# Optimization experiments

Hardware: AMD Instinct MI355X
Metric: run time of the kernel (lower is better)

Reference implementation:

```python
"""Hybrid autoregressive decoder trunk with four interleaved token mixers.

Layer i uses token mixer (i mod 4) alone and is followed by a dense squared-ReLU MLP:
  0: chunked spatial-gating MLP (gMLP style, causal 128x128 position mixing per channel group)
  1: short gated convolution (LFM2 style, B * conv3(C * h))
  2: multi-scale causal pooling (PoolFormer style, windows 2/4/8/16 per channel group)
  3: DSA sparse attention (lightning indexer -> top-k -> gathered MLA-style latent MQA attention)
Pre-RMSNorm before every sub-layer, plain residual adds, final RMSNorm. NoPE.

Inputs: x (BATCH, SEQ, D_MODEL) float32 plus per-layer weights (leading dim = number of
layers of that mixer type). Output: (BATCH, SEQ, D_MODEL).
"""
import jax, jax.numpy as jnp
from jax import lax

D_MODEL = 1024
BATCH = 16
SEQ = 4096
DEPTH = 4

N_MIXERS = 4
EPS = 1e-6
D_FF = 4 * D_MODEL

A_CHUNK = 128
A_GROUPS = 8
A_WIDTH = D_MODEL
A_GDIM = A_WIDTH // A_GROUPS

B_WIDTH = D_MODEL
B_KSIZE = 3

C_WINDOWS = (2, 4, 8, 16)
C_GROUPS = len(C_WINDOWS)
C_GDIM = D_MODEL // C_GROUPS

D_HEADS = 16
D_LAT = 128
D_VDIM = D_MODEL // D_HEADS
D_IDX_HEADS = 8
D_IDX_DIM = 64
D_TOPK_MAX = 256
D_QBLOCK = 128
D_SPLITS = (D_HEADS * D_LAT,
            D_HEADS * D_LAT + D_LAT,
            D_HEADS * D_LAT + D_LAT + D_IDX_HEADS * D_IDX_DIM,
            D_HEADS * D_LAT + D_LAT + D_IDX_HEADS * D_IDX_DIM + D_IDX_DIM)
D_IN_COLS = D_SPLITS[-1] + D_IDX_HEADS


def _type_counts():
    return [sum(1 for i in range(DEPTH) if i % N_MIXERS == m) for m in range(N_MIXERS)]


def rmsnorm(x, g):
    xf = x.astype(jnp.float32)
    y = xf * lax.rsqrt(jnp.mean(xf * xf, axis=-1, keepdims=True) + EPS)
    return (y * g.astype(jnp.float32)).astype(x.dtype)


def mixer_chunked_sgu(h, w_in, v_g, w_s, b_s, w_out):
    bsz, L, _ = h.shape
    z = jax.nn.gelu(h @ w_in)
    u, v = jnp.split(z, 2, axis=-1)
    v = rmsnorm(v, v_g)
    n = L // A_CHUNK
    v = v.reshape(bsz, n, A_CHUNK, A_GROUPS, A_GDIM)
    causal = jnp.tril(jnp.ones((A_CHUNK, A_CHUNK), dtype=bool))
    ws = jnp.where(causal[None], w_s, jnp.zeros_like(w_s)).astype(v.dtype)
    s = jnp.einsum('gts,bnsgc->bntgc', ws, v) + b_s.T.astype(v.dtype)[None, None, :, :, None]
    s = s.reshape(bsz, L, A_WIDTH)
    return (u * s) @ w_out


def mixer_short_conv(h, w_in, conv_w, w_out):
    bg, cg, hv = jnp.split(h @ w_in, 3, axis=-1)
    z = cg * hv
    y = lax.conv_general_dilated(z, conv_w.astype(z.dtype), window_strides=(1,),
                                 padding=[(B_KSIZE - 1, 0)],
                                 dimension_numbers=('NWC', 'WIO', 'NWC'),
                                 feature_group_count=B_WIDTH)
    return (bg * y) @ w_out


def mixer_multiscale_pool(h, w_in, w_grp, scale):
    bsz, L, _ = h.shape
    z = h @ w_in
    zf = z.astype(jnp.float32).reshape(bsz, L, C_GROUPS, C_GDIM)
    cs = jnp.cumsum(zf, axis=1)
    cs = jnp.concatenate([jnp.zeros_like(cs[:, :1]), cs], axis=1)
    t = jnp.arange(L)
    pooled = []
    for g, w in enumerate(C_WINDOWS):
        lo = jnp.maximum(t + 1 - w, 0)
        seg = cs[:, 1:, g] - cs[:, lo, g]
        cnt = (t + 1 - lo).astype(jnp.float32)
        pooled.append(seg / cnt[None, :, None])
    pooled = jnp.stack(pooled, axis=2) - zf
    y = jnp.einsum('blgc,gcd->blgd', pooled.astype(z.dtype), w_grp)
    return y.reshape(bsz, L, D_MODEL) * scale


def mixer_dsa(h, w_in, kv_g, w_uv, w_out):
    bsz, L, _ = h.shape
    topk = min(D_TOPK_MAX, L // 4)
    q, c, qi, ki, wi = jnp.split(h @ w_in, list(D_SPLITS), axis=-1)
    q = q.reshape(bsz, L, D_HEADS, D_LAT)
    c = rmsnorm(c, kv_g)
    qi = qi.reshape(bsz, L, D_IDX_HEADS, D_IDX_DIM)
    wi = wi * (D_IDX_HEADS ** -0.5 * D_IDX_DIM ** -0.5)
    n_blk = L // D_QBLOCK
    key_pos = jnp.arange(L)

    def to_blocks(a):
        return a.reshape(bsz, n_blk, D_QBLOCK, *a.shape[2:]).swapaxes(0, 1)

    def block(args):
        qb, qib, wib, blk = args
        qpos = blk * D_QBLOCK + jnp.arange(D_QBLOCK)
        logits = jnp.einsum('bthd,bsd->bths', qib, ki)
        score = jnp.einsum('bths,bth->bts', jax.nn.relu(logits).astype(jnp.float32),
                           wib.astype(jnp.float32))
        causal = key_pos[None, :] <= qpos[:, None]
        score = jnp.where(causal[None], score, -jnp.inf)
        _, idx = lax.top_k(score, topk)
        kv_sel = jax.vmap(lambda cb, ib: cb[ib])(c, idx)
        valid = idx <= qpos[None, :, None]
        att = jnp.einsum('bthd,btkd->bthk', qb, kv_sel).astype(jnp.float32) * (D_LAT ** -0.5)
        att = jnp.where(valid[:, :, None, :], att, -jnp.inf)
        p = jax.nn.softmax(att, axis=-1).astype(c.dtype)
        return jnp.einsum('bthk,btkd->bthd', p, kv_sel)

    o = lax.map(block, (to_blocks(q), to_blocks(qi), to_blocks(wi), jnp.arange(n_blk)))
    o = o.swapaxes(0, 1).reshape(bsz, L, D_HEADS, D_LAT)
    o = jnp.einsum('blhc,hcv->blhv', o, w_uv).reshape(bsz, L, D_HEADS * D_VDIM)
    return o @ w_out


def channel_mlp(h, w1, w2):
    a = jax.nn.relu(h @ w1)
    return (a * a) @ w2


def setup_inputs(seed: int = 0) -> dict:
    key = jax.random.key(seed)
    ks = iter(jax.random.split(key, 32))
    nA, nB, nC, nD = _type_counts()
    f32 = jnp.float32

    def nrm(shape, scale):
        return jax.random.normal(next(ks), shape, f32) * scale

    def gain(shape):
        return 1.0 + 0.02 * jax.random.normal(next(ks), shape, f32)

    return {
        "x": jax.random.normal(next(ks), (BATCH, SEQ, D_MODEL), f32),
        "norm_mix_g": gain((DEPTH, D_MODEL)),
        "norm_mlp_g": gain((DEPTH, D_MODEL)),
        "final_g": gain((D_MODEL,)),
        "a_w_in": nrm((nA, D_MODEL, 2 * A_WIDTH), D_MODEL ** -0.5),
        "a_v_g": gain((nA, A_WIDTH)),
        "a_w_s": nrm((nA, A_GROUPS, A_CHUNK, A_CHUNK), A_CHUNK ** -0.5),
        "a_b_s": gain((nA, A_GROUPS, A_CHUNK)),
        "a_w_out": nrm((nA, A_WIDTH, D_MODEL), A_WIDTH ** -0.5),
        "b_w_in": nrm((nB, D_MODEL, 3 * B_WIDTH), D_MODEL ** -0.5),
        "b_conv_w": nrm((nB, B_KSIZE, 1, B_WIDTH), B_KSIZE ** -0.5),
        "b_w_out": nrm((nB, B_WIDTH, D_MODEL), B_WIDTH ** -0.5),
        "c_w_in": nrm((nC, D_MODEL, D_MODEL), D_MODEL ** -0.5),
        "c_w_grp": nrm((nC, C_GROUPS, C_GDIM, C_GDIM), C_GDIM ** -0.5),
        "c_scale": gain((nC, D_MODEL)),
        "d_w_in": nrm((nD, D_MODEL, D_IN_COLS), D_MODEL ** -0.5),
        "d_kv_g": gain((nD, D_LAT)),
        "d_w_uv": nrm((nD, D_HEADS, D_LAT, D_VDIM), D_LAT ** -0.5),
        "d_w_out": nrm((nD, D_HEADS * D_VDIM, D_MODEL), (D_HEADS * D_VDIM) ** -0.5),
        "mlp_w1": nrm((DEPTH, D_MODEL, D_FF), D_MODEL ** -0.5),
        "mlp_w2": nrm((DEPTH, D_FF, D_MODEL), D_FF ** -0.5),
    }


def reference(x, norm_mix_g, norm_mlp_g, final_g, a_w_in, a_v_g, a_w_s, a_b_s, a_w_out,
              b_w_in, b_conv_w, b_w_out, c_w_in, c_w_grp, c_scale,
              d_w_in, d_kv_g, d_w_uv, d_w_out, mlp_w1, mlp_w2):
    for i in range(DEPTH):
        m, j = i % N_MIXERS, i // N_MIXERS
        h = rmsnorm(x, norm_mix_g[i])
        if m == 0:
            y = mixer_chunked_sgu(h, a_w_in[j], a_v_g[j], a_w_s[j], a_b_s[j], a_w_out[j])
        elif m == 1:
            y = mixer_short_conv(h, b_w_in[j], b_conv_w[j], b_w_out[j])
        elif m == 2:
            y = mixer_multiscale_pool(h, c_w_in[j], c_w_grp[j], c_scale[j])
        else:
            y = mixer_dsa(h, d_w_in[j], d_kv_g[j], d_w_uv[j], d_w_out[j])
        x = x + y
        x = x + channel_mlp(rmsnorm(x, norm_mlp_g[i]), mlp_w1[i], mlp_w2[i])
    return rmsnorm(x, final_g)
```

## Files before the change

### kernel.hip

```cpp
#include <hip/hip_runtime.h>
#include <hip/hip_cooperative_groups.h>
#include <cstdio>
namespace cg = cooperative_groups;

#ifndef PROBE_DUP
#define PROBE_DUP 0
#endif
#ifndef PROBE_TOPK
#define PROBE_TOPK 0
#endif
#define LAS __attribute__((address_space(3)))
typedef unsigned short bf16_t;
typedef short bf16x8 __attribute__((ext_vector_type(8)));
typedef float f32x4 __attribute__((ext_vector_type(4)));
typedef float f32x2 __attribute__((ext_vector_type(2)));
typedef unsigned u32x4 __attribute__((ext_vector_type(4)));
typedef unsigned u32x2 __attribute__((ext_vector_type(2)));
typedef unsigned short u16x4 __attribute__((ext_vector_type(4)));

constexpr int MTOK = 65536, DM = 1024, SEQ = 4096;
constexpr size_t MiB = 1ull << 20;
constexpr size_t WS_XB = 0;
constexpr size_t WS_BIG = 128 * MiB;
constexpr size_t WS_CN = 640 * MiB;
constexpr size_t WS_IDX = 656 * MiB;
constexpr size_t WS_SS = 800 * MiB;
constexpr size_t WS_BAR = 688 * MiB;
constexpr size_t WS_W = 692 * MiB;
constexpr size_t W_A_IN = WS_W + 0 * MiB, W_A_OUT = WS_W + 4 * MiB, W_A_S = WS_W + 6 * MiB, W_B_IN = WS_W + 7 * MiB, W_B_OUT = WS_W + 13 * MiB,
                 W_C_IN = WS_W + 15 * MiB, W_C_GRP = WS_W + 17 * MiB, W_D_IN = WS_W + 18 * MiB, W_D_COMB = WS_W + 24 * MiB, W_1 = WS_W + 28 * MiB, W_2 = WS_W + 60 * MiB;
constexpr int DSA_LD = 2816;
constexpr int LDS_BYTES = 131072 + 1024;
constexpr int NPHASE = 23;

struct Params {
    const float *x, *norm_mix_g, *norm_mlp_g, *final_g, *a_w_in, *a_v_g, *a_w_s, *a_b_s, *a_w_out, *b_w_in, *b_conv_w, *b_w_out, *c_w_in, *c_w_grp, *c_scale,
        *d_w_in, *d_kv_g, *d_w_uv, *d_w_out, *mlp_w1, *mlp_w2;
    float* out; unsigned char* ws; int ph_lo, ph_hi;
};

__device__ __forceinline__ unsigned cvt_pk_bf16(float lo, float hi) { unsigned r; asm volatile("v_cvt_pk_bf16_f32 %0, %1, %2" : "=v"(r) : "v"(lo), "v"(hi)); return r; }
__device__ __forceinline__ int opaque_tid(int wv) { int l; asm volatile("v_mbcnt_lo_u32_b32 %0, -1, 0\n\tv_mbcnt_hi_u32_b32 %0, -1, %0" : "=v"(l)); return wv * 64 + l; }
__device__ __forceinline__ float bflo(unsigned w) { return __uint_as_float(w << 16); }
__device__ __forceinline__ float bfhi(unsigned w) { return __uint_as_float(w & 0xffff0000u); }
__device__ __forceinline__ float wave_sum(float v) {
#pragma unroll
    for (int o = 32; o; o >>= 1) v += __shfl_xor(v, o);
    return v;
}
__device__ __forceinline__ float sum16(const float* p) { const f32x4 a = *(const f32x4*)p, b = *(const f32x4*)(p + 4), c = *(const f32x4*)(p + 8), d = *(const f32x4*)(p + 12);
    return (((a[0] + a[1]) + (a[2] + a[3])) + ((b[0] + b[1]) + (b[2] + b[3]))) + (((c[0] + c[1]) + (c[2] + c[3])) + ((d[0] + d[1]) + (d[2] + d[3]))); }
__device__ __forceinline__ float xrow16_max(float x) {
    auto s = __builtin_amdgcn_permlane16_swap(__float_as_uint(x), __float_as_uint(x), false, false);
    x = fmaxf(__uint_as_float(s[0]), __uint_as_float(s[1]));
    auto t = __builtin_amdgcn_permlane32_swap(__float_as_uint(x), __float_as_uint(x), false, false);
    return fmaxf(__uint_as_float(t[0]), __uint_as_float(t[1]));
}
__device__ __forceinline__ float xrow16_sum(float x) {
    auto s = __builtin_amdgcn_permlane16_swap(__float_as_uint(x), __float_as_uint(x), false, false);
    x = __uint_as_float(s[0]) + __uint_as_float(s[1]);
    auto t = __builtin_amdgcn_permlane32_swap(__float_as_uint(x), __float_as_uint(x), false, false);
    return __uint_as_float(t[0]) + __uint_as_float(t[1]);
}
__device__ __forceinline__ unsigned off_b(unsigned row, unsigned ch) { return 256u * row + 16u * (ch ^ (((row & 3) << 2) | ((row >> 2) & 3))); }
__device__ __forceinline__ bf16x8 tr_read2(unsigned a0, unsigned a1) {
    u16x4 lo, hi;
// ... 178 lines not shown
            PG8_BAR; PG8_WAIT_L(0); PG8_MMA(1, 0, At, B0); PG8_BAR; PG8_SCHED;
            PG8_STAGE(PG8_SB(1, 1), b3 + hstepB, voffB);
            PG8_WAIT_V(6); PG8_BAR; PG8_MMA(1, 1, At, B1); PG8_BAR;
        }
        E(acc, cur, wr, wc, fr, fq);
        if (!has_next) break;
#pragma unroll
        for (int a = 0; a < 2; ++a)
#pragma unroll
            for (int b = 0; b < 2; ++b)
#pragma unroll
                for (int m = 0; m < 4; ++m)
#pragma unroll
                    for (int n = 0; n < 2; ++n) acc[a][b][m][n] = (f32x4){0.f, 0.f, 0.f, 0.f};
        cur = nxt; cA = nA; cB = nB; ++ui;
    }
    PG8_WAIT_V(0);
    if (wr == 0) PG8_BAR;
    PG8_BAR;
#undef PG8_SA
#undef PG8_SB
#undef PG8_STAGE
#undef PG8_LDA
#undef PG8_LDB
#undef PG8_MMA
#undef PG8_WAIT_V
#undef PG8_WAIT_L
#undef PG8_BAR
#undef PG8_SCHED
}
}

__device__ void transpose_convert(int gw, int nw, int lane, const float* W, int K, int N, int Npad, bf16_t* Wt, int ldt, const float* rowgain, const float* colgain) {
    const int kb_n = K / 8, units = kb_n * (Npad / 256);
    for (int u = gw; u < units; u += nw) {
        const int k0 = (u % kb_n) * 8, n = (u / kb_n) * 256 + 4 * lane;
        f32x4 v[8];
        if (n < N) {
#pragma unroll
            for (int i = 0; i < 8; ++i) v[i] = *(const f32x4*)(W + (size_t)(k0 + i) * N + n);
            if (rowgain) {
#pragma unroll
                for (int i = 0; i < 8; ++i) v[i] *= rowgain[k0 + i];
            }
            if (colgain) { const f32x4 cgv = *(const f32x4*)(colgain + n);
#pragma unroll
                for (int i = 0; i < 8; ++i) v[i] *= cgv; }
        } else {
#pragma unroll
            for (int i = 0; i < 8; ++i) v[i] = (f32x4){0.f, 0.f, 0.f, 0.f};
        }
#pragma unroll
        for (int j = 0; j < 4; ++j) {
            u32x4 w; w.x = cvt_pk_bf16(v[0][j], v[1][j]); w.y = cvt_pk_bf16(v[2][j], v[3][j]); w.z = cvt_pk_bf16(v[4][j], v[5][j]); w.w = cvt_pk_bf16(v[6][j], v[7][j]);
            *(u32x4*)(Wt + (size_t)(n + j) * ldt + k0) = w;
        }
    }
}

__device__ void phase_prologue(const Params& p, LAS unsigned char* lds, int wv) {
    unsigned char* ws = p.ws;
    const int tid = opaque_tid(wv), lane = tid & 63, wave = tid >> 6;
    const int gw = blockIdx.x * 8 + wave, nw = gridDim.x * 8;
    const size_t gtid = (size_t)blockIdx.x * 512 + tid, gsz = (size_t)gridDim.x * 512;
    float* ss = (float*)(ws + WS_SS);
    bf16_t* xb = (bf16_t*)(ws + WS_XB);
    for (int row = blockIdx.x * 8 + wave; row < MTOK; row += gridDim.x * 8) {
        const f32x4* xr = (const f32x4*)(p.x + (size_t)row * DM); float sq = 0.f;
#pragma unroll
        for (int i = 0; i < 4; ++i) { const f32x4 v = xr[lane + 64 * i]; sq += (v[0] * v[0] + v[1] * v[1]) + (v[2] * v[2] + v[3] * v[3]);
            u32x2 w; w.x = cvt_pk_bf16(v[0], v[1]); w.y = cvt_pk_bf16(v[2], v[3]); *(u32x2*)(xb + (size_t)row * DM + (lane + 64 * i) * 4) = w; }
        sq = wave_sum(sq);
        if (lane < 16) ss[(size_t)row * 16 + lane] = lane == 0 ? sq : 0.f;
    }
    transpose_convert(gw, nw, lane, p.a_w_in, 1024, 2048, 2048, (bf16_t*)(ws + W_A_IN), 1024, p.norm_mix_g + 0 * DM, nullptr);
    transpose_convert(gw, nw, lane, p.a_w_out, 1024, 1024, 1024, (bf16_t*)(ws + W_A_OUT), 1024, nullptr, nullptr);
    transpose_convert(gw, nw, lane, p.b_w_in, 1024, 3072, 3072, (bf16_t*)(ws + W_B_IN), 1024, p.norm_mix_g + 1 * DM, nullptr);
    transpose_convert(gw, nw, lane, p.b_w_out, 1024, 1024, 1024, (bf16_t*)(ws + W_B_OUT), 1024, nullptr, nullptr);
    transpose_convert(gw, nw, lane, p.c_w_in, 1024, 1024, 1024, (bf16_t*)(ws + W_C_IN), 1024, p.norm_mix_g + 2 * DM, nullptr);
    for (int g = 0; g < 4; ++g)
        transpose_convert(gw, nw, lane, p.c_w_grp + (size_t)g * 65536, 256, 256, 256, (bf16_t*)(ws + W_C_GRP) + (size_t)g * 65536, 256, nullptr, p.c_scale + g * 256);
    transpose_convert(gw, nw, lane, p.d_w_in, 1024, 2760, DSA_LD, (bf16_t*)(ws + W_D_IN), 1024, p.norm_mix_g + 3 * DM, nullptr);
    for (int l = 0; l < 4; ++l) {
        transpose_convert(gw, nw, lane, p.mlp_w1 + (size_t)l * 4194304, 1024, 4096, 4096, (bf16_t*)(ws + W_1) + (size_t)l * 4194304, 1024, p.norm_mlp_g + l * DM, nullptr);
        transpose_convert(gw, nw, lane, p.mlp_w2 + (size_t)l * 4194304, 4096, 1024, 1024, (bf16_t*)(ws + W_2) + (size_t)l * 4194304, 4096, nullptr, nullptr);
    }
    { bf16_t* wsm = (bf16_t*)(ws + W_A_S);
      for (size_t i = gtid; i < (size_t)8 * 128 * 128; i += gsz) { const int s = (int)(i & 127), t = (int)((i >> 7) & 127); const float v = (s <= t) ? p.a_w_s[i] : 0.f; wsm[i] = (bf16_t)(cvt_pk_bf16(v, 0.f) & 0xffffu); } }
    { bf16_t* wc = (bf16_t*)(ws + W_D_COMB);
      for (int u = gw; u < 256 * 4; u += nw) {
          const int k0 = (u >> 2) * 8, n = (u & 3) * 256 + 4 * lane, h = k0 >> 7;
          const float* uv = p.d_w_uv + (size_t)k0 * 64; const float* wo = p.d_w_out + (size_t)h * 64 * 1024 + n;
          f32x4 a[8];
#pragma unroll
          for (int i = 0; i < 8; ++i) a[i] = (f32x4){0.f, 0.f, 0.f, 0.f};
#pragma unroll 4
          for (int v = 0; v < 64; ++v) { const f32x4 w4 = *(const f32x4*)(wo + (size_t)v * 1024);
#pragma unroll
              for (int i = 0; i < 8; ++i) a[i] += w4 * uv[i * 64 + v]; }
#pragma unroll
          for (int j = 0; j < 4; ++j) {
              u32x4 w; w.x = cvt_pk_bf16(a[0][j], a[1][j]); w.y = cvt_pk_bf16(a[2][j], a[3][j]); w.z = cvt_pk_bf16(a[4][j], a[5][j]); w.w = cvt_pk_bf16(a[6][j], a[7][j]);
              *(u32x4*)(wc + (size_t)(n + j) * 2048 + k0) = w; } } }
}

__device__ void phase_sgu(const Params& p, LAS unsigned char* lds, int wv) {
// ... 34 lines not shown
                    ad[2 * i] = ldsbase + ks * 8192 + off_b(8 * g4 + q, 2 * ct + (pp >> 1)) + 8 * (pp & 1); ad[2 * i + 1] = ldsbase + ks * 8192 + off_b(8 * g4 + 4 + q, 2 * ct + (pp >> 1)) + 8 * (pp & 1); }
                tr_read8(ad, Av);
#pragma unroll
                for (int i = 0; i < 4; ++i) acc[4 * cb + i] = __builtin_amdgcn_mfma_f32_16x16x32_bf16(Av[i], Bw, acc[4 * cb + i], 0, 0, 0);
            }
        }
#pragma unroll
        for (int ct = 0; ct < 8; ++ct) {
            const u32x2 uu = uu8[ct];
            u32x2 o; o.x = cvt_pk_bf16(bflo(uu.x) * (acc[ct][0] + bias), bfhi(uu.x) * (acc[ct][1] + bias)); o.y = cvt_pk_bf16(bflo(uu.y) * (acc[ct][2] + bias), bfhi(uu.y) * (acc[ct][3] + bias));
            *(u32x2*)(us + rowg * 1024 + g * 128 + 16 * ct + 4 * g4) = o;
        }
        __syncthreads();
    }
}

__device__ void phase_conv(const Params& p, int wv) {
    unsigned char* ws = p.ws; const bf16_t* bch = (const bf16_t*)(ws + WS_BIG); bf16_t* gated = (bf16_t*)(ws + WS_BIG + 384 * MiB);
    const size_t gtid = (size_t)blockIdx.x * 512 + opaque_tid(wv), gsz = (size_t)gridDim.x * 512;
    for (size_t it = gtid; it < (size_t)4096 * 128; it += gsz) {
        const int ch = (int)(it & 127) * 8, rb = (int)(it >> 7); const int r0 = rb * 16;
        float w0[8], w1[8], w2[8], zm2[8], zm1[8];
#pragma unroll
        for (int j = 0; j < 8; ++j) { w0[j] = p.b_conv_w[ch + j]; w1[j] = p.b_conv_w[1024 + ch + j]; w2[j] = p.b_conv_w[2048 + ch + j]; zm2[j] = 0.f; zm1[j] = 0.f; }
        const int tpos0 = r0 & (SEQ - 1);
        for (int d = 2; d >= 1; --d) {
            if (tpos0 - d >= 0) {
                const bf16_t* rp = bch + (size_t)(r0 - d) * 3072; const u32x4 c = *(const u32x4*)(rp + 1024 + ch), h = *(const u32x4*)(rp + 2048 + ch);
                float zz[8] = {bflo(c.x) * bflo(h.x), bfhi(c.x) * bfhi(h.x), bflo(c.y) * bflo(h.y), bfhi(c.y) * bfhi(h.y), bflo(c.z) * bflo(h.z), bfhi(c.z) * bfhi(h.z), bflo(c.w) * bflo(h.w), bfhi(c.w) * bfhi(h.w)};
#pragma unroll
                for (int j = 0; j < 8; ++j) { if (d == 2) zm2[j] = zz[j]; else zm1[j] = zz[j]; }
            }
        }
        for (int r = r0; r < r0 + 16; ++r) {
            const bf16_t* rp = bch + (size_t)r * 3072; const u32x4 b = *(const u32x4*)(rp + ch), c = *(const u32x4*)(rp + 1024 + ch), h = *(const u32x4*)(rp + 2048 + ch);
            float zz[8] = {bflo(c.x) * bflo(h.x), bfhi(c.x) * bfhi(h.x), bflo(c.y) * bflo(h.y), bfhi(c.y) * bfhi(h.y), bflo(c.z) * bflo(h.z), bfhi(c.z) * bfhi(h.z), bflo(c.w) * bflo(h.w), bfhi(c.w) * bfhi(h.w)};
            float bb[8] = {bflo(b.x), bfhi(b.x), bflo(b.y), bfhi(b.y), bflo(b.z), bfhi(b.z), bflo(b.w), bfhi(b.w)};
            float o[8];
#pragma unroll
            for (int j = 0; j < 8; ++j) { o[j] = bb[j] * (w0[j] * zm2[j] + w1[j] * zm1[j] + w2[j] * zz[j]); zm2[j] = zm1[j]; zm1[j] = zz[j]; }
            u32x4 w; w.x = cvt_pk_bf16(o[0], o[1]); w.y = cvt_pk_bf16(o[2], o[3]); w.z = cvt_pk_bf16(o[4], o[5]); w.w = cvt_pk_bf16(o[6], o[7]);
            *(u32x4*)(gated + (size_t)r * 1024 + ch) = w;
        }
    }
}

__device__ __forceinline__ void ld8(const bf16_t* ptr, float (&f)[8]) {
    const u32x4 v = *(const u32x4*)ptr; f[0] = bflo(v.x); f[1] = bfhi(v.x); f[2] = bflo(v.y); f[3] = bfhi(v.y); f[4] = bflo(v.z); f[5] = bfhi(v.z); f[6] = bflo(v.w); f[7] = bfhi(v.w);
}
__device__ void phase_pool(const Params& p, int wv) {
    unsigned char* ws = p.ws; const bf16_t* z = (const bf16_t*)(ws + WS_BIG); bf16_t* pooled = (bf16_t*)(ws + WS_BIG + 128 * MiB);
    const size_t gtid = (size_t)blockIdx.x * 512 + opaque_tid(wv), gsz = (size_t)gridDim.x * 512;
    for (size_t it = gtid; it < (size_t)2048 * 128; it += gsz) {
        const int lane = (int)(it & 63), wv = (int)(it >> 6), chunk = (wv & 3) * 32 + (lane & 31), rb = (wv >> 2) * 2 + (lane >> 5);
        const int ch = chunk * 8, w = 2 << (ch >> 8), r0 = rb * 32;
        float S[8];
#pragma unroll
        for (int j = 0; j < 8; ++j) S[j] = 0.f;
        const int tpos0 = r0 & (SEQ - 1);
        for (int d = 1; d <= w; ++d) {
            if (tpos0 - d >= 0) { float f[8]; ld8(z + (size_t)(r0 - d) * 1024 + ch, f);
#pragma unroll
                for (int j = 0; j < 8; ++j) S[j] += f[j]; }
        }
        for (int r = r0; r < r0 + 32; ++r) {
            const int tpos = r & (SEQ - 1); float f[8]; ld8(z + (size_t)r * 1024 + ch, f);
#pragma unroll
            for (int j = 0; j < 8; ++j) S[j] += f[j];
            if (tpos - w >= 0) { float o[8]; ld8(z + (size_t)(r - w) * 1024 + ch, o);
#pragma unroll
                for (int j = 0; j < 8; ++j) S[j] -= o[j]; }
            const int cnt = (tpos + 1 < w) ? tpos + 1 : w; const float inv = 1.0f / (float)cnt;
            u32x4 o; o.x = cvt_pk_bf16(S[0] * inv - f[0], S[1] * inv - f[1]); o.y = cvt_pk_bf16(S[2] * inv - f[2], S[3] * inv - f[3]);
            o.z = cvt_pk_bf16(S[4] * inv - f[4], S[5] * inv - f[5]); o.w = cvt_pk_bf16(S[6] * inv - f[6], S[7] * inv - f[7]);
            *(u32x4*)(pooled + (size_t)r * 1024 + ch) = o;
        }
    }
}

__device__ __forceinline__ int cnt_ge8(const unsigned* v, unsigned cand) {
    unsigned long long m0, m1, m2, m3, m4, m5, m6, m7;
    asm("v_cmp_le_u32_e64 %0, %8, %9\n\tv_cmp_le_u32_e64 %1, %8, %10\n\tv_cmp_le_u32_e64 %2, %8, %11\n\tv_cmp_le_u32_e64 %3, %8, %12\n\t"
        "v_cmp_le_u32_e64 %4, %8, %13\n\tv_cmp_le_u32_e64 %5, %8, %14\n\tv_cmp_le_u32_e64 %6, %8, %15\n\tv_cmp_le_u32_e64 %7, %8, %16"
        : "=&s"(m0), "=&s"(m1), "=&s"(m2), "=&s"(m3), "=&s"(m4), "=&s"(m5), "=&s"(m6), "=&s"(m7)
        : "s"(cand), "v"(v[0]), "v"(v[1]), "v"(v[2]), "v"(v[3]), "v"(v[4]), "v"(v[5]), "v"(v[6]), "v"(v[7]));
    return (__builtin_popcountll(m0) + __builtin_popcountll(m1)) + (__builtin_popcountll(m2) + __builtin_popcountll(m3)) +
           (__builtin_popcountll(m4) + __builtin_popcountll(m5)) + (__builtin_popcountll(m6) + __builtin_popcountll(m7));
}
__device__ void phase_topk(const Params& p, LAS unsigned char* lds, int wv) {
    unsigned char* ws = p.ws;
    const int tid = opaque_tid(wv), lane = tid & 63, wave = __builtin_amdgcn_readfirstlane(tid >> 6), g4 = lane >> 4, l15 = lane & 15;
    const bf16_t* din = (const bf16_t*)(ws + WS_BIG); bf16_t* cn = (bf16_t*)(ws + WS_CN); unsigned short* idx = (unsigned short*)(ws + WS_IDX);
    LAS unsigned short* S16 = (LAS unsigned short*)lds;
    constexpr int SROW = 4112;
    { const float kg0 = p.d_kv_g[2 * lane], kg1 = p.d_kv_g[2 * lane + 1];
      for (int row4 = (blockIdx.x * 8 + wave) * 4; row4 < MTOK; row4 += gridDim.x * 32) {
        unsigned raw[4];
#pragma unroll
        for (int j = 0; j < 4; ++j) raw[j] = *(const unsigned*)(din + (size_t)(row4 + j) * DSA_LD + 2048 + 2 * lane);
#pragma unroll
        for (int j = 0; j < 4; ++j) { const float a = bflo(raw[j]), b = bfhi(raw[j]);
            const float sq = wave_sum(a * a + b * b); const float rs = rsqrtf(sq * (1.0f / 128.0f) + 1e-6f);
            *(unsigned*)(cn + (size_t)(row4 + j) * 128 + 2 * lane) = cvt_pk_bf16(a * rs * kg0, b * rs * kg1); }
      } }
    for (int unit = blockIdx.x; unit < 4096; unit += gridDim.x) {
        const int pi = (unit / (2 * (int)gridDim.x)) * (int)gridDim.x + (unit % (int)gridDim.x), hi = (unit / (int)gridDim.x) & 1;
        const int b = pi >> 7, cc = pi & 127, qt = hi ? 255 - cc : cc, qpos0 = qt * 16; const size_t rowq0 = (size_t)b * SEQ + qpos0;
        bf16x8 Aq[8][2]; float wv[8][4];
// ... 222 lines not shown
    }
    nloc = mine > 0u ? mine : 1u; nx = cnt > 0u ? cnt : 1u;
}
__device__ __forceinline__ void xcd_barrier(const XcdBarrier& b, bool is_t0) {
    asm volatile("s_waitcnt vmcnt(0)" ::: "memory");
    __syncthreads();
    if (is_t0) {
        unsigned* bar = b.bar;
        __builtin_amdgcn_s_waitcnt(0);
        unsigned nloc = b.st[0], nx = b.st[1];
        if (nloc == 0u) { xcd_barrier_complete(bar, b.x, nloc, nx); b.st[0] = nloc; b.st[1] = nx; }
        const unsigned old = xb_add(&bar[XB_XSUB(b.x)], 1u);
        const unsigned gen = old / nloc;
        if (old + 1u == (gen + 1u) * nloc) {
            __builtin_amdgcn_fence(__ATOMIC_RELEASE, "agent");
            asm volatile("s_waitcnt vmcnt(0)" ::: "memory");
            const unsigned og = xb_add(&bar[XB_TOP], 1u);
            const unsigned tg = og / nx;
            if (og + 1u == (tg + 1u) * nx) xb_add(&bar[XB_TOPGEN], 1u);
            else XB_SPIN(xb_ld(&bar[XB_TOPGEN]) == tg, bar);
            __builtin_amdgcn_fence(__ATOMIC_ACQUIRE, "agent");
            xb_add(&bar[XB_XGEN(b.x)], 1u);
            asm volatile("s_waitcnt vmcnt(0)" ::: "memory");
        } else {
            XB_SPIN(xb_ld(&bar[XB_XGEN(b.x)]) == gen, bar);
            __builtin_amdgcn_fence(__ATOMIC_ACQUIRE, "agent");
            asm volatile("s_waitcnt vmcnt(0)" ::: "memory");
        }
    }
    __syncthreads();
}

enum { K_PRO = 0, K_GACT, K_GRES, K_SGU, K_CONV, K_POOL, K_TOPK, K_ATTN, K_FINAL };
struct PhaseDesc { int kind, act, lda, apn, N, K, ldc, ss_idx, xin_is_x, pad; size_t a_off, w_off; };
__device__ __forceinline__ PhaseDesc mk_act(int act, size_t w_off, int N, int ss_idx) { PhaseDesc d{}; d.kind = K_GACT; d.act = act; d.lda = 1024; d.apn = 0; d.N = N; d.K = 1024; d.ldc = N; d.ss_idx = ss_idx; d.a_off = WS_XB; d.w_off = w_off; return d; }
__device__ __forceinline__ PhaseDesc mk_res(size_t a_off, int lda, int apn, size_t w_off, int K, int xin_is_x, int ss_idx) { PhaseDesc d{}; d.kind = K_GRES; d.lda = lda; d.apn = apn; d.N = 1024; d.K = K; d.ss_idx = ss_idx; d.xin_is_x = xin_is_x; d.a_off = a_off; d.w_off = w_off; return d; }
__device__ __forceinline__ PhaseDesc mk_kind(int kind) { PhaseDesc d{}; d.kind = kind; return d; }
__device__ __forceinline__ PhaseDesc phase_desc(int ph) {
    switch (ph) {
    case 0: return mk_kind(K_PRO);
    case 1: return mk_act(1, W_A_IN, 2048, 0);
    case 2: return mk_kind(K_SGU);
    case 3: return mk_res(WS_BIG + 256 * MiB, 1024, 0, W_A_OUT, 1024, 1, 1);
    case 4: return mk_act(2, W_1 + 0 * 8 * MiB, 4096, 1);
    case 5: return mk_res(WS_BIG, 4096, 0, W_2 + 0 * 8 * MiB, 4096, 0, 2);
    case 6: return mk_act(0, W_B_IN, 3072, 2);
    case 7: return mk_kind(K_CONV);
    case 8: return mk_res(WS_BIG + 384 * MiB, 1024, 0, W_B_OUT, 1024, 0, 3);
    case 9: return mk_act(2, W_1 + 1 * 8 * MiB, 4096, 3);
    case 10: return mk_res(WS_BIG, 4096, 0, W_2 + 1 * 8 * MiB, 4096, 0, 4);
    case 11: return mk_act(0, W_C_IN, 1024, 4);
    case 12: return mk_kind(K_POOL);
    case 13: return mk_res(WS_BIG + 128 * MiB, 1024, 512, W_C_GRP, 256, 0, 5);
    case 14: return mk_act(2, W_1 + 2 * 8 * MiB, 4096, 5);
    case 15: return mk_res(WS_BIG, 4096, 0, W_2 + 2 * 8 * MiB, 4096, 0, 6);
    case 16: return mk_act(0, W_D_IN, DSA_LD, 6);
    case 17: return mk_kind(K_TOPK);
    case 18: return mk_kind(K_ATTN);
    case 19: return mk_res(WS_BIG, DSA_LD, 0, W_D_COMB, 2048, 0, 7);
    case 20: return mk_act(2, W_1 + 3 * 8 * MiB, 4096, 7);
    case 21: return mk_res(WS_BIG, 4096, 0, W_2 + 3 * 8 * MiB, 4096, 0, 8);
    default: return mk_kind(K_FINAL);
    }
}

__device__ __forceinline__ void run_phase(int ph, const Params& p, LAS unsigned char* lds, bool dry, int wv) {
    const PhaseDesc d = phase_desc(ph);
    unsigned char* ws = p.ws; float* ss = (float*)(ws + WS_SS);
    if (d.kind == K_GACT || d.kind == K_GRES) {
        pg8::Gemm g; g.A = (const bf16_t*)(ws + d.a_off); g.Bt = (const bf16_t*)(ws + d.w_off); g.M = MTOK; g.N = d.N; g.K = d.K; g.lda = d.lda; g.apn = d.apn;
        pg8::StaticOrder S; S.init(MTOK, d.N, gridDim.x, blockIdx.x);
        if (d.kind == K_GACT) { pg8::EpiAct E; E.O = (bf16_t*)(ws + WS_BIG); E.ldc = d.ldc; E.ss_in = ss + (size_t)d.ss_idx * MTOK * 16; E.ssv = ss + (size_t)9 * MTOK * 16; E.ACT = d.act; pg8::gemm_phase(lds, g, S, E, wv); }
        else { pg8::EpiResid E; E.xb = (bf16_t*)(ws + WS_XB); E.ss_out = ss + (size_t)d.ss_idx * MTOK * 16; pg8::gemm_phase(lds, g, S, E, wv); }
    }
    else if (d.kind == K_PRO) phase_prologue(p, lds, wv);
    else if (d.kind == K_SGU) phase_sgu(p, lds, wv);
    else if (d.kind == K_CONV) phase_conv(p, wv);
    else if (d.kind == K_POOL) phase_pool(p, wv);
    else if (d.kind == K_TOPK) phase_topk(p, lds, wv);
    else if (d.kind == K_ATTN) phase_attn(p, lds, dry, wv);
    else phase_final(p, wv);
}

__global__ void __launch_bounds__(512, 2) fwd_megakernel(Params p) {
    extern __shared__ __attribute__((aligned(16))) unsigned char lds_raw[];
    LAS unsigned char* lds = (LAS unsigned char*)lds_raw;
    const int wv = __builtin_amdgcn_readfirstlane((int)threadIdx.x >> 6);
    volatile LAS unsigned* bst = (volatile LAS unsigned*)(lds + 131584);
    XcdBarrier xbar; xbar.bar = (unsigned*)(p.ws + WS_BAR); xbar.x = 0; xbar.st = bst;
    if (p.ph_hi - p.ph_lo > 1) {
        if (threadIdx.x == 0) { bst[0] = 0u; bst[1] = 0u; }
        __syncthreads();
        xbar = xcd_barrier_post((unsigned*)(p.ws + WS_BAR), bst, threadIdx.x == 0);
    }
    for (int ph = p.ph_lo; ph < p.ph_hi; ++ph) {
#if PROBE_DUP
        const int reps = ((PROBE_DUP >> ph) & 1) ? 2 : 1;
        for (int r = 0; r < reps; ++r) { run_phase(ph, p, lds, r + 1 < reps, wv); if (r + 1 < reps) cg::this_grid().sync(); }
#else
        run_phase(ph, p, lds, false, wv);
#endif
        if (ph + 1 < p.ph_hi) { if (ph == p.ph_lo) cg::this_grid().sync(); else xcd_barrier(xbar, opaque_tid(wv) == 0); }
    }
}

#ifndef MK_MULTI
// ... 34 lines not shown
```

Baseline: 8.930 ms.

## Split MLP GEMMs into row quarters and batch loads in conv/pool/prologue

Each dense MLP layer is split into four row-quarter phases that alternate up-projection and down-projection, so the 4096-wide activation intermediate for a quarter of the tokens can stay cache-resident instead of being written out in full before being read back. The phase count grows from 23 to 47, which adds grid barriers. Separately, the conv, pool, prologue and weight-transpose loops issue several rows of loads before computing, to raise memory-level parallelism. The extra barriers and smaller GEMMs, which give less parallelism per phase, may offset the locality gain.

```diff
diff --git a/kernel.hip b/kernel.hip
--- a/kernel.hip
+++ b/kernel.hip
@@ -31,7 +31,7 @@
                  W_C_IN = WS_W + 15 * MiB, W_C_GRP = WS_W + 17 * MiB, W_D_IN = WS_W + 18 * MiB, W_D_COMB = WS_W + 24 * MiB, W_1 = WS_W + 28 * MiB, W_2 = WS_W + 60 * MiB;
 constexpr int DSA_LD = 2816;
 constexpr int LDS_BYTES = 131072 + 1024;
-constexpr int NPHASE = 23;
+constexpr int NPHASE = 47;
 
 struct Params {
     const float *x, *norm_mix_g, *norm_mlp_g, *final_g, *a_w_in, *a_v_g, *a_w_s, *a_b_s, *a_w_out, *b_w_in, *b_conv_w, *b_w_out, *c_w_in, *c_w_grp, *c_scale,
@@ -276,28 +276,29 @@
 }
 
 __device__ void transpose_convert(int gw, int nw, int lane, const float* W, int K, int N, int Npad, bf16_t* Wt, int ldt, const float* rowgain, const float* colgain) {
-    const int kb_n = K / 8, units = kb_n * (Npad / 256);
+    const int kb_n = K / 16, units = kb_n * (Npad / 256);
     for (int u = gw; u < units; u += nw) {
-        const int k0 = (u % kb_n) * 8, n = (u / kb_n) * 256 + 4 * lane;
-        f32x4 v[8];
+        const int k0 = (u % kb_n) * 16, n = (u / kb_n) * 256 + 4 * lane;
+        f32x4 v[16];
         if (n < N) {
 #pragma unroll
-            for (int i = 0; i < 8; ++i) v[i] = *(const f32x4*)(W + (size_t)(k0 + i) * N + n);
+            for (int i = 0; i < 16; ++i) v[i] = *(const f32x4*)(W + (size_t)(k0 + i) * N + n);
             if (rowgain) {
 #pragma unroll
-                for (int i = 0; i < 8; ++i) v[i] *= rowgain[k0 + i];
+                for (int i = 0; i < 16; ++i) v[i] *= rowgain[k0 + i];
             }
             if (colgain) { const f32x4 cgv = *(const f32x4*)(colgain + n);
 #pragma unroll
-                for (int i = 0; i < 8; ++i) v[i] *= cgv; }
+                for (int i = 0; i < 16; ++i) v[i] *= cgv; }
         } else {
 #pragma unroll
-            for (int i = 0; i < 8; ++i) v[i] = (f32x4){0.f, 0.f, 0.f, 0.f};
+            for (int i = 0; i < 16; ++i) v[i] = (f32x4){0.f, 0.f, 0.f, 0.f};
         }
 #pragma unroll
         for (int j = 0; j < 4; ++j) {
-            u32x4 w; w.x = cvt_pk_bf16(v[0][j], v[1][j]); w.y = cvt_pk_bf16(v[2][j], v[3][j]); w.z = cvt_pk_bf16(v[4][j], v[5][j]); w.w = cvt_pk_bf16(v[6][j], v[7][j]);
-            *(u32x4*)(Wt + (size_t)(n + j) * ldt + k0) = w;
+            u32x4 w0, w1; w0.x = cvt_pk_bf16(v[0][j], v[1][j]); w0.y = cvt_pk_bf16(v[2][j], v[3][j]); w0.z = cvt_pk_bf16(v[4][j], v[5][j]); w0.w = cvt_pk_bf16(v[6][j], v[7][j]);
+            w1.x = cvt_pk_bf16(v[8][j], v[9][j]); w1.y = cvt_pk_bf16(v[10][j], v[11][j]); w1.z = cvt_pk_bf16(v[12][j], v[13][j]); w1.w = cvt_pk_bf16(v[14][j], v[15][j]);
+            u32x4* dst = (u32x4*)(Wt + (size_t)(n + j) * ldt + k0); dst[0] = w0; dst[1] = w1;
         }
     }
 }
@@ -309,13 +310,19 @@
     const size_t gtid = (size_t)blockIdx.x * 512 + tid, gsz = (size_t)gridDim.x * 512;
     float* ss = (float*)(ws + WS_SS);
     bf16_t* xb = (bf16_t*)(ws + WS_XB);
-    for (int row = blockIdx.x * 8 + wave; row < MTOK; row += gridDim.x * 8) {
-        const f32x4* xr = (const f32x4*)(p.x + (size_t)row * DM); float sq = 0.f;
-#pragma unroll
-        for (int i = 0; i < 4; ++i) { const f32x4 v = xr[lane + 64 * i]; sq += (v[0] * v[0] + v[1] * v[1]) + (v[2] * v[2] + v[3] * v[3]);
-            u32x2 w; w.x = cvt_pk_bf16(v[0], v[1]); w.y = cvt_pk_bf16(v[2], v[3]); *(u32x2*)(xb + (size_t)row * DM + (lane + 64 * i) * 4) = w; }
-        sq = wave_sum(sq);
-        if (lane < 16) ss[(size_t)row * 16 + lane] = lane == 0 ? sq : 0.f;
+    for (int row2 = (blockIdx.x * 8 + wave) * 2; row2 < MTOK; row2 += gridDim.x * 16) {
+        f32x4 xv[2][4];
+#pragma unroll
+        for (int k = 0; k < 2; ++k)
+#pragma unroll
+            for (int i = 0; i < 4; ++i) xv[k][i] = ((const f32x4*)(p.x + (size_t)(row2 + k) * DM))[lane + 64 * i];
+#pragma unroll
+        for (int k = 0; k < 2; ++k) { const int row = row2 + k; float sq = 0.f;
+#pragma unroll
+            for (int i = 0; i < 4; ++i) { const f32x4 v = xv[k][i]; sq += (v[0] * v[0] + v[1] * v[1]) + (v[2] * v[2] + v[3] * v[3]);
+                u32x2 w; w.x = cvt_pk_bf16(v[0], v[1]); w.y = cvt_pk_bf16(v[2], v[3]); *(u32x2*)(xb + (size_t)row * DM + (lane + 64 * i) * 4) = w; }
+            sq = wave_sum(sq);
+            if (lane < 16) ss[(size_t)row * 16 + lane] = lane == 0 ? sq : 0.f; }
     }
     transpose_convert(gw, nw, lane, p.a_w_in, 1024, 2048, 2048, (bf16_t*)(ws + W_A_IN), 1024, p.norm_mix_g + 0 * DM, nullptr);
     transpose_convert(gw, nw, lane, p.a_w_out, 1024, 1024, 1024, (bf16_t*)(ws + W_A_OUT), 1024, nullptr, nullptr);
@@ -416,15 +423,21 @@
                 for (int j = 0; j < 8; ++j) { if (d == 2) zm2[j] = zz[j]; else zm1[j] = zz[j]; }
             }
         }
-        for (int r = r0; r < r0 + 16; ++r) {
-            const bf16_t* rp = bch + (size_t)r * 3072; const u32x4 b = *(const u32x4*)(rp + ch), c = *(const u32x4*)(rp + 1024 + ch), h = *(const u32x4*)(rp + 2048 + ch);
-            float zz[8] = {bflo(c.x) * bflo(h.x), bfhi(c.x) * bfhi(h.x), bflo(c.y) * bflo(h.y), bfhi(c.y) * bfhi(h.y), bflo(c.z) * bflo(h.z), bfhi(c.z) * bfhi(h.z), bflo(c.w) * bflo(h.w), bfhi(c.w) * bfhi(h.w)};
-            float bb[8] = {bflo(b.x), bfhi(b.x), bflo(b.y), bfhi(b.y), bflo(b.z), bfhi(b.z), bflo(b.w), bfhi(b.w)};
-            float o[8];
-#pragma unroll
-            for (int j = 0; j < 8; ++j) { o[j] = bb[j] * (w0[j] * zm2[j] + w1[j] * zm1[j] + w2[j] * zz[j]); zm2[j] = zm1[j]; zm1[j] = zz[j]; }
-            u32x4 w; w.x = cvt_pk_bf16(o[0], o[1]); w.y = cvt_pk_bf16(o[2], o[3]); w.z = cvt_pk_bf16(o[4], o[5]); w.w = cvt_pk_bf16(o[6], o[7]);
-            *(u32x4*)(gated + (size_t)r * 1024 + ch) = w;
+        for (int r4 = r0; r4 < r0 + 16; r4 += 4) {
+            u32x4 bq[4], cq[4], hq[4];
+#pragma unroll
+            for (int k = 0; k < 4; ++k) { const bf16_t* rp = bch + (size_t)(r4 + k) * 3072; bq[k] = *(const u32x4*)(rp + ch); cq[k] = *(const u32x4*)(rp + 1024 + ch); hq[k] = *(const u32x4*)(rp + 2048 + ch); }
+#pragma unroll
+            for (int k = 0; k < 4; ++k) {
+                const u32x4 b = bq[k], c = cq[k], h = hq[k];
+                float zz[8] = {bflo(c.x) * bflo(h.x), bfhi(c.x) * bfhi(h.x), bflo(c.y) * bflo(h.y), bfhi(c.y) * bfhi(h.y), bflo(c.z) * bflo(h.z), bfhi(c.z) * bfhi(h.z), bflo(c.w) * bflo(h.w), bfhi(c.w) * bfhi(h.w)};
+                float bb[8] = {bflo(b.x), bfhi(b.x), bflo(b.y), bfhi(b.y), bflo(b.z), bfhi(b.z), bflo(b.w), bfhi(b.w)};
+                float o[8];
+#pragma unroll
+                for (int j = 0; j < 8; ++j) { o[j] = bb[j] * (w0[j] * zm2[j] + w1[j] * zm1[j] + w2[j] * zz[j]); zm2[j] = zm1[j]; zm1[j] = zz[j]; }
+                u32x4 w; w.x = cvt_pk_bf16(o[0], o[1]); w.y = cvt_pk_bf16(o[2], o[3]); w.z = cvt_pk_bf16(o[4], o[5]); w.w = cvt_pk_bf16(o[6], o[7]);
+                *(u32x4*)(gated + (size_t)(r4 + k) * 1024 + ch) = w;
+            }
         }
     }
 }
@@ -447,17 +460,25 @@
 #pragma unroll
                 for (int j = 0; j < 8; ++j) S[j] += f[j]; }
         }
-        for (int r = r0; r < r0 + 32; ++r) {
-            const int tpos = r & (SEQ - 1); float f[8]; ld8(z + (size_t)r * 1024 + ch, f);
-#pragma unroll
-            for (int j = 0; j < 8; ++j) S[j] += f[j];
-            if (tpos - w >= 0) { float o[8]; ld8(z + (size_t)(r - w) * 1024 + ch, o);
-#pragma unroll
-                for (int j = 0; j < 8; ++j) S[j] -= o[j]; }
-            const int cnt = (tpos + 1 < w) ? tpos + 1 : w; const float inv = 1.0f / (float)cnt;
-            u32x4 o; o.x = cvt_pk_bf16(S[0] * inv - f[0], S[1] * inv - f[1]); o.y = cvt_pk_bf16(S[2] * inv - f[2], S[3] * inv - f[3]);
-            o.z = cvt_pk_bf16(S[4] * inv - f[4], S[5] * inv - f[5]); o.w = cvt_pk_bf16(S[6] * inv - f[6], S[7] * inv - f[7]);
-            *(u32x4*)(pooled + (size_t)r * 1024 + ch) = o;
+        for (int r4 = r0; r4 < r0 + 32; r4 += 4) {
+            u32x4 fa[4], oa[4];
+#pragma unroll
+            for (int k = 0; k < 4; ++k) { const int r = r4 + k; fa[k] = *(const u32x4*)(z + (size_t)r * 1024 + ch);
+                const int rr = ((r & (SEQ - 1)) - w >= 0) ? r - w : r; oa[k] = *(const u32x4*)(z + (size_t)rr * 1024 + ch); }
+#pragma unroll
+            for (int k = 0; k < 4; ++k) {
+                const int r = r4 + k, tpos = r & (SEQ - 1);
+                float f[8] = {bflo(fa[k].x), bfhi(fa[k].x), bflo(fa[k].y), bfhi(fa[k].y), bflo(fa[k].z), bfhi(fa[k].z), bflo(fa[k].w), bfhi(fa[k].w)};
+#pragma unroll
+                for (int j = 0; j < 8; ++j) S[j] += f[j];
+                if (tpos - w >= 0) { float o[8] = {bflo(oa[k].x), bfhi(oa[k].x), bflo(oa[k].y), bfhi(oa[k].y), bflo(oa[k].z), bfhi(oa[k].z), bflo(oa[k].w), bfhi(oa[k].w)};
+#pragma unroll
+                    for (int j = 0; j < 8; ++j) S[j] -= o[j]; }
+                const int cnt = (tpos + 1 < w) ? tpos + 1 : w; const float inv = 1.0f / (float)cnt;
+                u32x4 o; o.x = cvt_pk_bf16(S[0] * inv - f[0], S[1] * inv - f[1]); o.y = cvt_pk_bf16(S[2] * inv - f[2], S[3] * inv - f[3]);
+                o.z = cvt_pk_bf16(S[4] * inv - f[4], S[5] * inv - f[5]); o.w = cvt_pk_bf16(S[6] * inv - f[6], S[7] * inv - f[7]);
+                *(u32x4*)(pooled + (size_t)r * 1024 + ch) = o;
+            }
         }
     }
 }
@@ -746,34 +767,36 @@
 }
 
 enum { K_PRO = 0, K_GACT, K_GRES, K_SGU, K_CONV, K_POOL, K_TOPK, K_ATTN, K_FINAL };
-struct PhaseDesc { int kind, act, lda, apn, N, K, ldc, ss_idx, xin_is_x, pad; size_t a_off, w_off; };
-__device__ __forceinline__ PhaseDesc mk_act(int act, size_t w_off, int N, int ss_idx) { PhaseDesc d{}; d.kind = K_GACT; d.act = act; d.lda = 1024; d.apn = 0; d.N = N; d.K = 1024; d.ldc = N; d.ss_idx = ss_idx; d.a_off = WS_XB; d.w_off = w_off; return d; }
-__device__ __forceinline__ PhaseDesc mk_res(size_t a_off, int lda, int apn, size_t w_off, int K, int xin_is_x, int ss_idx) { PhaseDesc d{}; d.kind = K_GRES; d.lda = lda; d.apn = apn; d.N = 1024; d.K = K; d.ss_idx = ss_idx; d.xin_is_x = xin_is_x; d.a_off = a_off; d.w_off = w_off; return d; }
+struct PhaseDesc { int kind, act, lda, apn, N, K, ldc, ss_idx, m0, M; size_t a_off, w_off; };
+__device__ __forceinline__ PhaseDesc mk_act(int act, size_t w_off, int N, int ss_idx) { PhaseDesc d{}; d.kind = K_GACT; d.act = act; d.lda = 1024; d.apn = 0; d.N = N; d.K = 1024; d.ldc = N; d.ss_idx = ss_idx; d.m0 = 0; d.M = MTOK; d.a_off = WS_XB; d.w_off = w_off; return d; }
+__device__ __forceinline__ PhaseDesc mk_res(size_t a_off, int lda, int apn, size_t w_off, int K, int ss_idx) { PhaseDesc d{}; d.kind = K_GRES; d.lda = lda; d.apn = apn; d.N = 1024; d.K = K; d.ss_idx = ss_idx; d.m0 = 0; d.M = MTOK; d.a_off = a_off; d.w_off = w_off; return d; }
 __device__ __forceinline__ PhaseDesc mk_kind(int kind) { PhaseDesc d{}; d.kind = kind; return d; }
+constexpr int MLP_Q = 4, MQ = MTOK / MLP_Q;
+__device__ __forceinline__ PhaseDesc mk_mlp(int l, int j) {
+    const int q = j >> 1;
+    if ((j & 1) == 0) { PhaseDesc d = mk_act(2, W_1 + (size_t)l * 8 * MiB, 4096, 2 * l + 1); d.m0 = q * MQ; d.M = MQ; d.a_off = WS_XB + (size_t)q * MQ * 1024 * 2; return d; }
+    PhaseDesc d = mk_res(WS_BIG, 4096, 0, W_2 + (size_t)l * 8 * MiB, 4096, 2 * l + 2); d.m0 = q * MQ; d.M = MQ; return d;
+}
 __device__ __forceinline__ PhaseDesc phase_desc(int ph) {
+    if (ph >= 4 && ph < 12) return mk_mlp(0, ph - 4);
+    if (ph >= 15 && ph < 23) return mk_mlp(1, ph - 15);
+    if (ph >= 26 && ph < 34) return mk_mlp(2, ph - 26);
+    if (ph >= 38 && ph < 46) return mk_mlp(3, ph - 38);
     switch (ph) {
     case 0: return mk_kind(K_PRO);
     case 1: return mk_act(1, W_A_IN, 2048, 0);
     case 2: return mk_kind(K_SGU);
-    case 3: return mk_res(WS_BIG + 256 * MiB, 1024, 0, W_A_OUT, 1024, 1, 1);
-    case 4: return mk_act(2, W_1 + 0 * 8 * MiB, 4096, 1);
-    case 5: return mk_res(WS_BIG, 4096, 0, W_2 + 0 * 8 * MiB, 4096, 0, 2);
-    case 6: return mk_act(0, W_B_IN, 3072, 2);
-    case 7: return mk_kind(K_CONV);
-    case 8: return mk_res(WS_BIG + 384 * MiB, 1024, 0, W_B_OUT, 1024, 0, 3);
-    case 9: return mk_act(2, W_1 + 1 * 8 * MiB, 4096, 3);
-    case 10: return mk_res(WS_BIG, 4096, 0, W_2 + 1 * 8 * MiB, 4096, 0, 4);
-    case 11: return mk_act(0, W_C_IN, 1024, 4);
-    case 12: return mk_kind(K_POOL);
-    case 13: return mk_res(WS_BIG + 128 * MiB, 1024, 512, W_C_GRP, 256, 0, 5);
-    case 14: return mk_act(2, W_1 + 2 * 8 * MiB, 4096, 5);
-    case 15: return mk_res(WS_BIG, 4096, 0, W_2 + 2 * 8 * MiB, 4096, 0, 6);
-    case 16: return mk_act(0, W_D_IN, DSA_LD, 6);
-    case 17: return mk_kind(K_TOPK);
-    case 18: return mk_kind(K_ATTN);
-    case 19: return mk_res(WS_BIG, DSA_LD, 0, W_D_COMB, 2048, 0, 7);
-    case 20: return mk_act(2, W_1 + 3 * 8 * MiB, 4096, 7);
-    case 21: return mk_res(WS_BIG, 4096, 0, W_2 + 3 * 8 * MiB, 4096, 0, 8);
+    case 3: return mk_res(WS_BIG + 256 * MiB, 1024, 0, W_A_OUT, 1024, 1);
+    case 12: return mk_act(0, W_B_IN, 3072, 2);
+    case 13: return mk_kind(K_CONV);
+    case 14: return mk_res(WS_BIG + 384 * MiB, 1024, 0, W_B_OUT, 1024, 3);
+    case 23: return mk_act(0, W_C_IN, 1024, 4);
+    case 24: return mk_kind(K_POOL);
+    case 25: return mk_res(WS_BIG + 128 * MiB, 1024, 512, W_C_GRP, 256, 5);
+    case 34: return mk_act(0, W_D_IN, DSA_LD, 6);
+    case 35: return mk_kind(K_TOPK);
+    case 36: return mk_kind(K_ATTN);
+    case 37: return mk_res(WS_BIG, DSA_LD, 0, W_D_COMB, 2048, 7);
     default: return mk_kind(K_FINAL);
     }
 }
@@ -782,10 +805,10 @@
     const PhaseDesc d = phase_desc(ph);
     unsigned char* ws = p.ws; float* ss = (float*)(ws + WS_SS);
     if (d.kind == K_GACT || d.kind == K_GRES) {
-        pg8::Gemm g; g.A = (const bf16_t*)(ws + d.a_off); g.Bt = (const bf16_t*)(ws + d.w_off); g.M = MTOK; g.N = d.N; g.K = d.K; g.lda = d.lda; g.apn = d.apn;
-        pg8::StaticOrder S; S.init(MTOK, d.N, gridDim.x, blockIdx.x);
-        if (d.kind == K_GACT) { pg8::EpiAct E; E.O = (bf16_t*)(ws + WS_BIG); E.ldc = d.ldc; E.ss_in = ss + (size_t)d.ss_idx * MTOK * 16; E.ssv = ss + (size_t)9 * MTOK * 16; E.ACT = d.act; pg8::gemm_phase(lds, g, S, E, wv); }
-        else { pg8::EpiResid E; E.xb = (bf16_t*)(ws + WS_XB); E.ss_out = ss + (size_t)d.ss_idx * MTOK * 16; pg8::gemm_phase(lds, g, S, E, wv); }
+        pg8::Gemm g; g.A = (const bf16_t*)(ws + d.a_off); g.Bt = (const bf16_t*)(ws + d.w_off); g.M = d.M; g.N = d.N; g.K = d.K; g.lda = d.lda; g.apn = d.apn;
+        pg8::StaticOrder S; S.init(d.M, d.N, gridDim.x, blockIdx.x);
+        if (d.kind == K_GACT) { pg8::EpiAct E; E.O = (bf16_t*)(ws + WS_BIG); E.ldc = d.ldc; E.ss_in = ss + ((size_t)d.ss_idx * MTOK + d.m0) * 16; E.ssv = ss + (size_t)9 * MTOK * 16; E.ACT = d.act; pg8::gemm_phase(lds, g, S, E, wv); }
+        else { pg8::EpiResid E; E.xb = (bf16_t*)(ws + WS_XB) + (size_t)d.m0 * DM; E.ss_out = ss + ((size_t)d.ss_idx * MTOK + d.m0) * 16; pg8::gemm_phase(lds, g, S, E, wv); }
     }
     else if (d.kind == K_PRO) phase_prologue(p, lds, wv);
     else if (d.kind == K_SGU) phase_sgu(p, lds, wv);
```

After: 8.872 ms. Within noise of the previous version (-0.6%).
